# Kernel tuning notes

Hardware: AMD Instinct MI355X
Metric: run time of the kernel (lower is better)

## Reference

```python
"""Hybrid bidirectional encoder layer: a multi-head latent attention branch and a differential attention branch run in parallel on the same pre-RMSNormed input.

Each branch output is multiplied by its own SiLU gate path, projected to D_MODEL, and merged with per-channel sigmoid gates computed from the input. One output projection and a residual add follow. 16 learned meta tokens are prepended before the first layer and dropped at the end.

Inputs:  x (BATCH, SEQ, D_MODEL) float32, plus parameters (see setup_inputs).
Output:  (BATCH, SEQ, D_MODEL).
"""
import math
import jax, jax.numpy as jnp
from jax import lax
import numpy as np

D_MODEL = 2048
BATCH = 8
SEQ = 2048
DEPTH = 1

N_META = 16
Q_BLOCK = 128
EPS = 1e-6

MLA_HEADS = 16
MLA_Q_RANK = 768
MLA_KV_RANK = 512
MLA_NOPE = 128
MLA_ROPE = 64
MLA_V = 128
MLA_QK = MLA_NOPE + MLA_ROPE
MLA_WIDTH = MLA_HEADS * MLA_V
ROPE_THETA = 10000.0

DIFF_HEADS = 8
DIFF_QK = 128
DIFF_V = 2 * DIFF_QK
DIFF_WIDTH = DIFF_HEADS * DIFF_V
DIFF_QK_WIDTH = DIFF_HEADS * 2 * DIFF_QK

REL_BUCKETS = 32
REL_MAX_DIST = 128

IN_SPLITS = (MLA_Q_RANK, MLA_KV_RANK, MLA_ROPE, MLA_WIDTH,
             DIFF_QK_WIDTH, DIFF_QK_WIDTH, DIFF_WIDTH, DIFF_WIDTH,
             D_MODEL, D_MODEL)
IN_WIDTH = sum(IN_SPLITS)


def rmsnorm(x, g):
    xf = x.astype(jnp.float32)
    y = xf * lax.rsqrt(jnp.mean(xf * xf, axis=-1, keepdims=True) + EPS)
    return (y * g.astype(jnp.float32)).astype(x.dtype)


def apply_rope(x, pos):
    half = x.shape[-1] // 2
    inv = ROPE_THETA ** (-jnp.arange(half, dtype=jnp.float32) / half)
    ang = pos.astype(jnp.float32)[:, None] * inv[None, :]
    cos = jnp.cos(ang)[None, :, None, :]
    sin = jnp.sin(ang)[None, :, None, :]
    x1 = x[..., :half].astype(jnp.float32)
    x2 = x[..., half:].astype(jnp.float32)
    out = jnp.concatenate([x1 * cos - x2 * sin, x2 * cos + x1 * sin], axis=-1)
    return out.astype(x.dtype)


def t5_bucket(rel):
    nb = REL_BUCKETS // 2
    max_exact = nb // 2
    ret = jnp.where(rel > 0, nb, 0)
    n = jnp.abs(rel)
    nf = jnp.maximum(n, 1).astype(jnp.float32)
    large = max_exact + (jnp.log(nf / max_exact) / math.log(REL_MAX_DIST / max_exact)
                         * (nb - max_exact)).astype(jnp.int32)
    large = jnp.minimum(large, nb - 1)
    return ret + jnp.where(n < max_exact, n, large)


def _to_blocks(t, n_blk):
    pad = n_blk * Q_BLOCK - t.shape[1]
    t = jnp.pad(t, [(0, 0), (0, pad)] + [(0, 0)] * (t.ndim - 2))
    t = t.reshape((t.shape[0], n_blk, Q_BLOCK) + t.shape[2:])
    return jnp.moveaxis(t, 1, 0)


def _from_blocks(o, L):
    o = jnp.moveaxis(o, 0, 1)
    o = o.reshape((o.shape[0], -1) + o.shape[3:])
    return o[:, :L]


def mla_attention(q, k, v):
    L = q.shape[1]
    n_blk = -(-L // Q_BLOCK)
    scale = MLA_QK ** -0.5

    def body(qb):
        s = jnp.einsum("bqhd,bkhd->bhqk", qb, k, preferred_element_type=jnp.float32) * scale
        p = jax.nn.softmax(s, axis=-1).astype(v.dtype)
        return jnp.einsum("bhqk,bkhd->bqhd", p, v)

    return _from_blocks(lax.map(body, _to_blocks(q, n_blk)), L)


def diff_attention(q1, q2, k1, k2, v, lam, rel_bias):
    L = q1.shape[1]
    n_blk = -(-L // Q_BLOCK)
    scale = DIFF_QK ** -0.5
    kpos = jnp.arange(L, dtype=jnp.int32)
    qpos_blocks = jnp.arange(n_blk * Q_BLOCK, dtype=jnp.int32).reshape(n_blk, Q_BLOCK)

    def body(args):
        q1b, q2b, qpos = args
        bias = rel_bias[t5_bucket(kpos[None, :] - qpos[:, None])]
        bias = jnp.transpose(bias, (2, 0, 1)).astype(jnp.float32)[None]
        s1 = jnp.einsum("bqhd,bkhd->bhqk", q1b, k1, preferred_element_type=jnp.float32) * scale + bias
        s2 = jnp.einsum("bqhd,bkhd->bhqk", q2b, k2, preferred_element_type=jnp.float32) * scale + bias
        a = jax.nn.softmax(s1, axis=-1) - lam * jax.nn.softmax(s2, axis=-1)
        return jnp.einsum("bhqk,bkhd->bqhd", a.astype(v.dtype), v)

    out = lax.map(body, (_to_blocks(q1, n_blk), _to_blocks(q2, n_blk), qpos_blocks))
    return _from_blocks(out, L)


def hybrid_layer(h, pos, rel_bias, norm_in, w_in, q_a_norm, kv_a_norm, w_uq, w_ukv,
                 mla_q_norm, mla_k_norm, diff_q_norm, diff_k_norm, diff_lambda,
                 diff_subln, w_branch_a, w_branch_b, w_out, layer_idx):
    B, L, _ = h.shape
    u = rmsnorm(h, norm_in)
    proj = u @ w_in
    split_at = [int(i) for i in np.cumsum(IN_SPLITS)[:-1]]
    c_q, c_kv, k_rope, z_a, q_d, k_d, v_d, z_b, g_a, g_b = jnp.split(proj, split_at, axis=-1)

    q = (rmsnorm(c_q, q_a_norm) @ w_uq).reshape(B, L, MLA_HEADS, MLA_QK)
    kv = (rmsnorm(c_kv, kv_a_norm) @ w_ukv).reshape(B, L, MLA_HEADS, MLA_NOPE + MLA_V)
    k_nope, v_a = kv[..., :MLA_NOPE], kv[..., MLA_NOPE:]
    k_r = jnp.broadcast_to(k_rope[:, :, None, :], (B, L, MLA_HEADS, MLA_ROPE))
    k = jnp.concatenate([k_nope, k_r], axis=-1)
    q = rmsnorm(q, mla_q_norm)
    k = rmsnorm(k, mla_k_norm)
    q = jnp.concatenate([q[..., :MLA_NOPE], apply_rope(q[..., MLA_NOPE:], pos)], axis=-1)
    k = jnp.concatenate([k[..., :MLA_NOPE], apply_rope(k[..., MLA_NOPE:], pos)], axis=-1)
    o_a = mla_attention(q, k, v_a).reshape(B, L, MLA_WIDTH) * jax.nn.silu(z_a)

    q_d = rmsnorm(q_d.reshape(B, L, DIFF_HEADS, 2, DIFF_QK), diff_q_norm)
    k_d = rmsnorm(k_d.reshape(B, L, DIFF_HEADS, 2, DIFF_QK), diff_k_norm)
    v_d = v_d.reshape(B, L, DIFF_HEADS, DIFF_V)
    lam_init = 0.8 - 0.6 * math.exp(-0.3 * layer_idx)
    lv = diff_lambda.astype(jnp.float32)
    lam = jnp.exp(jnp.sum(lv[0] * lv[1])) - jnp.exp(jnp.sum(lv[2] * lv[3])) + lam_init
    o_b = diff_attention(q_d[..., 0, :], q_d[..., 1, :], k_d[..., 0, :], k_d[..., 1, :],
                         v_d, lam, rel_bias)
    o_b = rmsnorm(o_b, diff_subln) * (1.0 - lam_init)
    o_b = o_b.reshape(B, L, DIFF_WIDTH) * jax.nn.silu(z_b)

    m = jax.nn.sigmoid(g_a) * (o_a @ w_branch_a) + jax.nn.sigmoid(g_b) * (o_b @ w_branch_b)
    return h + m @ w_out


def setup_inputs(seed: int = 0) -> dict:
    key = jax.random.key(seed)
    ks = jax.random.split(key, 18)
    f32 = jnp.float32

    def nrm(k, shape, scale):
        return jax.random.normal(k, shape, f32) * scale

    def gain(k, shape):
        return 1.0 + 0.02 * jax.random.normal(k, shape, f32)

    Lr = DEPTH
    return {
        "x": nrm(ks[0], (BATCH, SEQ, D_MODEL), 1.0),
        "meta_tokens": nrm(ks[1], (N_META, D_MODEL), 1.0),
        "rel_bias": nrm(ks[2], (REL_BUCKETS, DIFF_HEADS), 0.5),
        "norm_in": gain(ks[3], (Lr, D_MODEL)),
        "w_in": nrm(ks[4], (Lr, D_MODEL, IN_WIDTH), D_MODEL ** -0.5),
        "q_a_norm": gain(ks[5], (Lr, MLA_Q_RANK)),
        "kv_a_norm": gain(ks[6], (Lr, MLA_KV_RANK)),
        "w_uq": nrm(ks[7], (Lr, MLA_Q_RANK, MLA_HEADS * MLA_QK), MLA_Q_RANK ** -0.5),
        "w_ukv": nrm(ks[8], (Lr, MLA_KV_RANK, MLA_HEADS * (MLA_NOPE + MLA_V)), MLA_KV_RANK ** -0.5),
        "mla_q_norm": gain(ks[9], (Lr, MLA_QK)),
        "mla_k_norm": gain(ks[10], (Lr, MLA_QK)),
        "diff_q_norm": gain(ks[11], (Lr, DIFF_QK)),
        "diff_k_norm": gain(ks[12], (Lr, DIFF_QK)),
        "diff_lambda": nrm(ks[13], (Lr, 4, DIFF_QK), 0.1),
        "diff_subln": gain(ks[14], (Lr, DIFF_V)),
        "w_branch_a": nrm(ks[15], (Lr, MLA_WIDTH, D_MODEL), MLA_WIDTH ** -0.5),
        "w_branch_b": nrm(ks[16], (Lr, DIFF_WIDTH, D_MODEL), DIFF_WIDTH ** -0.5),
        "w_out": nrm(ks[17], (Lr, D_MODEL, D_MODEL), D_MODEL ** -0.5),
    }


def reference(x, meta_tokens, rel_bias, norm_in, w_in, q_a_norm, kv_a_norm, w_uq, w_ukv,
              mla_q_norm, mla_k_norm, diff_q_norm, diff_k_norm, diff_lambda, diff_subln,
              w_branch_a, w_branch_b, w_out):
    B = x.shape[0]
    meta = jnp.broadcast_to(meta_tokens[None].astype(x.dtype), (B, N_META, x.shape[-1]))
    h = jnp.concatenate([meta, x], axis=1)
    pos = jnp.arange(h.shape[1], dtype=jnp.int32)
    for l in range(DEPTH):
        h = hybrid_layer(h, pos, rel_bias, norm_in[l], w_in[l], q_a_norm[l], kv_a_norm[l],
                         w_uq[l], w_ukv[l], mla_q_norm[l], mla_k_norm[l], diff_q_norm[l],
                         diff_k_norm[l], diff_lambda[l], diff_subln[l], w_branch_a[l],
                         w_branch_b[l], w_out[l], l)
    return h[:, N_META:]
```

## Files before the change

### kernel.hip

```cpp
#include <hip/hip_runtime.h>
#include <hip/hip_cooperative_groups.h>
#include <math.h>
#include <stdint.h>
#include <cstdio>
namespace mk {
namespace cg = cooperative_groups;
#define LAS __attribute__((address_space(3)))
typedef unsigned short bf16;
typedef short bf16x8 __attribute__((ext_vector_type(8)));
typedef short s16x4 __attribute__((ext_vector_type(4)));
typedef float f32x4 __attribute__((ext_vector_type(4)));
typedef float f32x2 __attribute__((ext_vector_type(2)));
typedef float f32x16 __attribute__((ext_vector_type(16)));
typedef unsigned u32x4 __attribute__((ext_vector_type(4)));
typedef unsigned u32x2 __attribute__((ext_vector_type(2)));
typedef __bf16 bf16x2_t __attribute__((ext_vector_type(2)));
typedef __attribute__((address_space(1))) float GF;

constexpr int DM = 2048, NBATCH = 8, SEQ = 2048, NMETA = 16;
constexpr int HB = 4, MH = HB * SEQ, MHK = MH + 256;
constexpr int NIN = 15872;
constexpr int INW = 15680;
constexpr float EPS = 1e-6f, LOG2E = 1.4426950408889634f;
constexpr float QS_MLA = 0.07216878364870322f * LOG2E;
constexpr float QS_DIFF = 0.08838834764831845f * LOG2E;
constexpr int NWAVES = 8, NTHREADS = 512;
constexpr int T_CQ = 0, T_CKV = 3, T_KR = 5, T_ZA = 6, T_QD = 14, T_KD = 22, T_VD = 30, T_ZB = 38, T_GA = 46, T_GB = 54, T_END = 62;

constexpr size_t al(size_t x) { return (x + 4095) / 4096 * 4096; }
constexpr size_t WS_WIN = 0;
constexpr size_t WS_WUQ = WS_WIN + al((size_t)NIN * 2048 * 2);
constexpr size_t WS_WUKV = WS_WUQ + al((size_t)4096 * 768 * 2);
constexpr size_t WS_WA = WS_WUKV + al((size_t)4096 * 512 * 2);
constexpr size_t WS_WB = WS_WA + al((size_t)2048 * 2048 * 2);
constexpr size_t WS_WO = WS_WB + al((size_t)2048 * 2048 * 2);
constexpr size_t WS_UMETA = WS_WO + al((size_t)2048 * 2048 * 2);
constexpr size_t WS_TAB = WS_UMETA + al((size_t)256 * 2048 * 2);
constexpr size_t TAB_COS = 0, TAB_SIN = (size_t)2064 * 32 * 4, TAB_BIAS = 2 * TAB_SIN, TAB_LAM = TAB_BIAS + 8 * 260 * 4;
constexpr size_t WS_CQ = WS_TAB + al(TAB_LAM + 64);
constexpr size_t WS_CKV = WS_CQ + al((size_t)MHK * 768 * 2);
constexpr size_t WS_KR = WS_CKV + al((size_t)MHK * 512 * 2);
constexpr size_t WS_SSP = WS_KR + al((size_t)MHK * 64 * 2);
constexpr size_t SZ_ACT = al((size_t)MHK * 2048 * 2);
constexpr size_t WS_ZA = WS_SSP + al((size_t)MHK * 16 * 4);
constexpr size_t WS_QD = WS_ZA + SZ_ACT, WS_KD = WS_QD + SZ_ACT, WS_VD = WS_KD + SZ_ACT, WS_ZB = WS_VD + SZ_ACT, WS_SA = WS_ZB + SZ_ACT, WS_SB = WS_SA + SZ_ACT;
constexpr size_t WS_QM = WS_SB + SZ_ACT;
constexpr size_t WS_KM = WS_QM + al((size_t)MHK * 3072 * 2);
constexpr size_t WS_VM = WS_KM + al((size_t)MHK * 3072 * 2);
constexpr size_t WS_END = WS_VM + SZ_ACT;
constexpr size_t WS_MB = WS_VM;
constexpr size_t O1S_BYTES = (size_t)256 * 8 * 32 * 256 * 4;
static_assert(WS_WUKV - WS_WIN >= O1S_BYTES, "O1 stash of half 1 overlays WIN_T|WUQ_T");
static_assert(WS_END <= (size_t)512 * 1024 * 1024, "workspace");

constexpr int LDS_RING = 0, RING_BYTES = 131072;
constexpr int LDS_X = RING_BYTES;
constexpr int LDS_X2 = LDS_X + 8192;
constexpr int LDS_WSC = LDS_X2 + 1024;
constexpr int LDS_WSS = LDS_WSC + 2048;
constexpr int LDS_BT = LDS_WSS + 1024;
constexpr int LDS_BYTES = 147456;

struct Params {
    const float* in[18];
    float* out; unsigned char* ws;
};

#define CAS __attribute__((address_space(4)))
typedef const float* cfp_t; typedef float* fp_t; typedef unsigned char* ucp_t;
__device__ __forceinline__ const float* kin(int k) { const volatile CAS cfp_t* kp = (const volatile CAS cfp_t*)__builtin_amdgcn_kernarg_segment_ptr(); return kp[k]; }
__device__ __forceinline__ float* kout() { const volatile CAS fp_t* kp = (const volatile CAS fp_t*)__builtin_amdgcn_kernarg_segment_ptr(); return kp[18]; }
__device__ __forceinline__ unsigned char* kws() { const volatile CAS ucp_t* kp = (const volatile CAS ucp_t*)__builtin_amdgcn_kernarg_segment_ptr(); return kp[19]; }
__device__ __forceinline__ unsigned char* wsp(unsigned char* ws, size_t off) { unsigned k = (unsigned)(off >> 12); asm volatile("" : "+s"(k)); return ws + ((size_t)k << 12); }
__device__ __forceinline__ unsigned cvtpk(float lo, float hi) { f32x2 v = {lo, hi}; bf16x2_t b = __builtin_convertvector(v, bf16x2_t); return __builtin_bit_cast(unsigned, b); }
__device__ __forceinline__ float bflo(unsigned u) { return __builtin_bit_cast(float, u << 16); }
__device__ __forceinline__ float bfhi(unsigned u) { return __builtin_bit_cast(float, u & 0xffff0000u); }
__device__ __forceinline__ float silu_f(float v) { return v * __builtin_amdgcn_rcpf(1.f + __expf(-v)); }
__device__ __forceinline__ float sigm_f(float v) { return __builtin_amdgcn_rcpf(1.f + __expf(-v)); }
__device__ __forceinline__ float wave_sum(float v) {
#pragma unroll
    for (int o = 1; o < 64; o <<= 1) v += __shfl_xor(v, o);
    return v;
}
__device__ __forceinline__ int crow(int r, int hi) { return (r & 3) + 8 * (r >> 2) + 4 * hi; }
__device__ __forceinline__ int opaque(int x) { asm volatile("" : "+v"(x)); return x; }
#define LDS_WAIT() asm volatile("s_waitcnt lgkmcnt(0)" ::: "memory")
#define SBAR() __builtin_amdgcn_sched_barrier(0)

constexpr int BM = 256, BK = 64, HALF = 128, HTB = HALF * BK * 2, NXCD = 8, WGM = 8;
__device__ __forceinline__ int lds_byte(int r, int c) { const int st = (r >> 4) * 2 + (c >> 5), rr = r & 15, cc = c & 31, ob = rr * 64 + cc * 2; return st * 1024 + (ob ^ (((ob >> 9) & 1) << 5)); }
__device__ __forceinline__ void stage_rc(int b, int& R, int& C) { const int st = b / 1024, sb = b % 1024, swz = sb ^ (((sb >> 9) & 1) << 5); R = (st >> 1) * 16 + swz / 64; C = (st & 1) * 32 + (swz % 64) / 2; }
__device__ __forceinline__ int perm32(int rho) { const int n = rho >> 4, i = rho & 15; return 8 * (i >> 2) + 4 * n + (i & 3); }

struct Unit { const char* A; const char* B; int pm, pn, kind; };
struct TileOrder {
    int nM, nN, nwg, G, c;
    __device__ void init(int nM_, int nN_, int G_, int c_) { nM = nM_; nN = nN_; nwg = nM * nN; G = G_; c = c_; }
    __device__ bool tile(int i, int& pm, int& pn) const {
        const long L = (long)i * G + c; if (L >= nwg) return false;
        int wgid = (int)L; { const int q = nwg / NXCD, r = nwg % NXCD, xcd = wgid % NXCD, off = wgid / NXCD; wgid = (xcd < r ? xcd * (q + 1) : r * (q + 1) + (xcd - r) * q) + off; }
        const int nig = WGM * nN, gid = wgid / nig, fm = gid * WGM, gsz = (nM - fm) < WGM ? (nM - fm) : WGM;
        pm = fm + ((wgid % nig) % gsz); pn = (wgid % nig) / gsz; return true;
    }
};

typedef f32x4 Acc[2][2][4][2];

template <class Epi, class Sched>
__device__ __forceinline__ void gemm_phase(LAS unsigned char* lds, const int lda, const int ldb, const int nt, const Sched& S, const Epi& E) {
    const int tid = opaque(threadIdx.x), wid = __builtin_amdgcn_readfirstlane(tid >> 6), lane = tid & 63, wr = wid >> 2, wc = wid & 3, fr = lane & 15, fq = lane >> 4;
    unsigned voffA[2], voffB[2];
#pragma unroll
    for (int i = 0; i < 2; ++i) { int R, C; stage_rc(tid * 16 + i * 8192, R, C); const int Rb = (R & ~31) + perm32(R & 31);
        voffA[i] = (unsigned)(R * lda + C) * 2u; voffB[i] = (unsigned)(Rb * ldb + C) * 2u; }
    const size_t kstep = (size_t)(BK * 2);
    const size_t hstepA = (size_t)HALF * lda * 2, hstepB = (size_t)HALF * ldb * 2;
    const unsigned ldsw = (unsigned)wid * 1024u;
    const int aoff = lds_byte(wr * 64 + fr, fq * 8), boff = lds_byte(wc * 32 + fr, fq * 8);
#define PG8_SA(b, h) (((b) * 2 + (h)) * HTB)
#define PG8_SB(b, h) ((4 + (b) * 2 + (h)) * HTB)
// ... 249 lines not shown
        if (hf == 0) X2[rr] = sr;
        float ss[2][4][2]; tile_half_ss(acc, lds, wr, wc, fr, fq, ss);
        const f32x4 g0 = *(const f32x4*)(gk + colw), g1 = *(const f32x4*)(gk + colw + 4);
        bf16* kdst = (bf16*)(wsp(ws, WS_KM)); bf16* vdst = (bf16*)(wsp(ws, WS_VM));
#pragma unroll
        for (int ai = 0; ai < 2; ++ai)
#pragma unroll
            for (int m = 0; m < 4; ++m) { const int trow = ai * 128 + wr * 64 + m * 16 + fr; const int row = u.pm * 256 + trow;
                const float rs = __builtin_amdgcn_rsqf((ss[ai][m][0] + X2[trow]) * (1.f / 192.f) + EPS);
                *(u32x4*)(kdst + (size_t)row * 3072 + h * 192 + colw) = pack8(acc[ai][0][m][0] * g0 * rs, acc[ai][0][m][1] * g1 * rs);
                *(u32x4*)(vdst + (size_t)row * 2048 + h * 128 + colw) = pack8(acc[ai][1][m][0], acc[ai][1][m][1]); }
        { const LAS float* X = (const LAS float*)(lds + LDS_X); const f32x4 pv = *(const LAS f32x4*)(X + (rr * 2 + 0) * 4);
          const float rs = __builtin_amdgcn_rsqf(((pv[0] + pv[1]) + (pv[2] + pv[3]) + sr) * (1.f / 192.f) + EPS);
          const int pos = (u.pm < 32) ? NMETA + (rrow & (SEQ - 1)) : (rr < NMETA ? rr : 0);
          const float* ctab = (const float*)(wsp(ws, WS_TAB) + TAB_COS) + pos * 32; const float* stab = (const float*)(wsp(ws, WS_TAB) + TAB_SIN) + pos * 32;
#pragma unroll
          for (int j = 0; j < 4; ++j) { const int g = hf * 4 + j; const int i0 = 4 * g;
              const f32x4 c = *(const f32x4*)(ctab + i0), s = *(const f32x4*)(stab + i0), gg1 = *(const f32x4*)(gk + 128 + i0), gg2 = *(const f32x4*)(gk + 160 + i0);
              f32x4 x1 = {bflo(kv[j][0]), bfhi(kv[j][0]), bflo(kv[j][1]), bfhi(kv[j][1])}, x2 = {bflo(kv[j][2]), bfhi(kv[j][2]), bflo(kv[j][3]), bfhi(kv[j][3])};
              x1 = x1 * gg1 * rs; x2 = x2 * gg2 * rs;
              *(u32x4*)(kdst + (size_t)rrow * 3072 + h * 192 + 128 + g * 8) = pack8(x1 * c - x2 * s, x2 * c + x1 * s); } }
        return false;
    }
};
struct SchedP2KV {
    TileOrder T; const char* CKV; const char* W;
    __device__ __forceinline__ bool next(int i, Unit& u) const {
        int pm, pn; if (!T.tile(i, pm, pn)) return false;
        u.pm = pm; u.pn = pn; u.kind = 0; u.A = CKV + (size_t)pm * 256 * 512 * 2; u.B = W + (size_t)pn * 256 * 512 * 2; return true;
    }
};

struct EpiP4 {
    unsigned char* ws;
    __device__ __forceinline__ bool operator()(Acc& acc, const Unit& u, int wr, int wc, int fr, int fq, LAS unsigned char* lds) const {
        fr = opaque(fr); fq = opaque(fq);
        const int row0 = u.pm * 256 + wr * 64 + fr; const int col0 = u.pn * 256 + wc * 32 + 8 * fq;
        const bf16* sa = (const bf16*)(wsp(ws, WS_SA)); const bf16* sb = (const bf16*)(wsp(ws, WS_SB)); bf16* mb = (bf16*)(wsp(ws, WS_MB));
#pragma unroll
        for (int ai = 0; ai < 2; ++ai)
#pragma unroll
            for (int m = 0; m < 4; ++m) { const int row = row0 + ai * 128 + m * 16;
#pragma unroll
                for (int bj = 0; bj < 2; ++bj) { const size_t off = (size_t)row * 2048 + col0 + bj * 128;
                    const u32x4 b = *(const u32x4*)(sb + off);
                    const f32x4 b0 = {bflo(b[0]), bfhi(b[0]), bflo(b[1]), bfhi(b[1])}, b1 = {bflo(b[2]), bfhi(b[2]), bflo(b[3]), bfhi(b[3])};
                    if (u.kind == 0) { const u32x4 a = *(const u32x4*)(sa + off);
                        const f32x4 a0 = {bflo(a[0]), bfhi(a[0]), bflo(a[1]), bfhi(a[1])}, a1 = {bflo(a[2]), bfhi(a[2]), bflo(a[3]), bfhi(a[3])};
#pragma unroll
                        for (int e = 0; e < 4; ++e) { acc[ai][bj][m][0][e] *= a0[e] * __builtin_amdgcn_rcpf(b0[e]); acc[ai][bj][m][1][e] *= a1[e] * __builtin_amdgcn_rcpf(b1[e]); } }
                    else *(u32x4*)(mb + off) = pack8(acc[ai][bj][m][0] * b0, acc[ai][bj][m][1] * b1); } }
        return u.kind == 0;
    }
};
struct SchedP4 {
    TileOrder T; const char* OA; const char* OB; const char* WA; const char* WB;
    __device__ __forceinline__ bool next(int i, Unit& u) const {
        int pm, pn; if (!T.tile(i >> 1, pm, pn)) return false;
        u.pm = pm; u.pn = pn; u.kind = i & 1;
        u.A = ((i & 1) ? OB : OA) + (size_t)pm * 256 * 2048 * 2; u.B = ((i & 1) ? WB : WA) + (size_t)pn * 256 * 2048 * 2; return true;
    }
};
struct EpiP5 {
    const float* x; float* out;
    __device__ __forceinline__ bool operator()(Acc& acc, const Unit& u, int wr, int wc, int fr, int fq, LAS unsigned char* lds) const {
        fr = opaque(fr); fq = opaque(fq);
        const int row0 = u.pm * 256 + wr * 64 + fr; const int col0 = u.pn * 256 + wc * 32 + 8 * fq;
#pragma unroll
        for (int ai = 0; ai < 2; ++ai)
#pragma unroll
            for (int m = 0; m < 4; ++m) { const int row = row0 + ai * 128 + m * 16;
#pragma unroll
                for (int bj = 0; bj < 2; ++bj) { const size_t off = (size_t)row * 2048 + col0 + bj * 128;
                    const f32x4 x0 = *(const f32x4*)(x + off), x1 = *(const f32x4*)(x + off + 4);
                    *(f32x4*)(out + off) = x0 + acc[ai][bj][m][0]; *(f32x4*)(out + off + 4) = x1 + acc[ai][bj][m][1]; } }
        return false;
    }
};
struct SchedP5 {
    TileOrder T; const char* MB; const char* WO;
    __device__ __forceinline__ bool next(int i, Unit& u) const {
        int pm, pn; if (!T.tile(i, pm, pn)) return false;
        u.pm = pm; u.pn = pn; u.kind = 0; u.A = MB + (size_t)pm * 256 * 2048 * 2; u.B = WO + (size_t)pn * 256 * 2048 * 2; return true;
    }
};

constexpr float NEGBIG = -1e30f;
constexpr float THR_L2 = 8.f * LOG2E;
template <int NCB> __device__ __forceinline__ int v_st(int k, int c) { const int kk = (k & ~0xC) | ((k & 4) << 1) | ((k & 8) >> 1); return ((kk >> 3) * NCB + (c >> 5)) * 512 + ((kk & 7) * 32 + (c & 31)) * 2; }
__device__ __forceinline__ int v_rd_base(int lane) { return ((lane & 3) << 3) | (((lane >> 2) & 3) << 6) | (((lane >> 4) & 1) << 5) | (((lane >> 5) & 1) << 8); }
template <int OFF> __device__ __forceinline__ s16x4 tr_read(int vb) { s16x4 r; asm volatile("ds_read_b64_tr_b16 %0, %1 offset:%2" : "=&v"(r) : "v"(vb), "i"(OFF) : "memory"); return r; }
template <int D0, int NCB> __device__ __forceinline__ void pv_one(f32x16& od, int vb, bf16x8 pa0, bf16x8 pa1, bf16x8 pa2, bf16x8 pa3) {
    constexpr int KS = NCB * 1024, HF = NCB * 512;
// ... 74 lines not shown
        { auto rr = __builtin_amdgcn_permlane32_swap(__float_as_uint(pmax), __float_as_uint(pmax), false, false); pmax = fmaxf(__uint_as_float(rr[0]), __uint_as_float(rr[1])); } \
        float alpha = 1.f; \
        if (!__all(pmax - m_reg <= THR_L2)) { const float mn = fmaxf(m_reg, pmax); alpha = __builtin_amdgcn_exp2f(m_reg - mn); m_reg = mn; \
            if (hi == 0) al_l[r32] = alpha; asm volatile("s_waitcnt lgkmcnt(0)" ::: "memory"); \
            _Pragma("unroll") for (int d = 0; d < ND0; ++d) \
                _Pragma("unroll") for (int r = 0; r < 16; ++r) o[d][r] *= al_l[crow(r, hi)]; } \
        float ps = 0.f; \
        _Pragma("unroll") for (int r = 0; r < 16; ++r) { p0[r] = __builtin_amdgcn_exp2f(p0[r] - m_reg); ps += p0[r]; } \
        _Pragma("unroll") for (int r = 0; r < 16; ++r) { p1[r] = __builtin_amdgcn_exp2f(p1[r] - m_reg); ps += p1[r]; } \
        { auto rr = __builtin_amdgcn_permlane32_swap(__float_as_uint(ps), __float_as_uint(ps), false, false); ps = __uint_as_float(rr[0]) + __uint_as_float(rr[1]); } \
        l_reg = l_reg * alpha + ps; \
        bf16x8 pa0, pa1, pa2, pa3; \
        PK4(p0, 0, pa0); PK4(p0, 8, pa1); PK4(p1, 0, pa2); PK4(p1, 8, pa3); \
        SBAR(); \
        PV<DV>::run(o, vb0 + (B_) * VB, pa0, pa1, pa2, pa3); } while (0)
#define XSTEP(META_, TR_, B_) STEP(META_, TR_, B_)
    DMA(0, 0); __syncthreads();
    DMA(1, 1); XSTEP(true, 0, 0); __syncthreads();
#pragma unroll 1
    for (int t = 1; t < 33; t += 2) {
        DMA(t + 1, 0); XSTEP(false, t - 1, 1); __syncthreads();
        if (t + 2 < 33) DMA(t + 2, 1);
        XSTEP(false, t, 0); __syncthreads();
    }
#undef XSTEP
#undef STEP
#undef PK4
#undef LOADK
#undef MMAK
#undef DMA
    l_out = l_reg;
}

__device__ __forceinline__ void mla_unit(unsigned char* ws, int bl, int h, int qb, LAS unsigned char* ldsb) {
    const int tid = opaque(threadIdx.x); int lane = tid & 63, r32 = lane & 31, hi = lane >> 5; const int wid = __builtin_amdgcn_readfirstlane(tid >> 6);
    char* lds = (char*)ldsb; float* wsc = (float*)(lds + LDS_WSC) + wid * 64;
    const size_t rb = (size_t)bl * SEQ; const int q0 = qb * 256;
    const bf16* QM = (const bf16*)(wsp(ws, WS_QM)); const bf16* KM = (const bf16*)(wsp(ws, WS_KM)); const bf16* VM = (const bf16*)(wsp(ws, WS_VM));
    f32x16 o[4]; float l;
    attn_pass<192, 128, false>(o, l, QM + (rb + q0) * 3072 + h * 192, 3072, KM + rb * 3072 + h * 192, KM + (size_t)MH * 3072 + h * 192, 3072,
                               VM + rb * 2048 + h * 128, VM + (size_t)MH * 2048 + h * 128, 2048, q0, ldsb);
    lane = opaque(lane); r32 = lane & 31; hi = lane >> 5;
    if (hi == 0) wsc[r32] = l; LDS_WAIT();
    bf16* stg = (bf16*)(lds + wid * 8192);
#pragma unroll
    for (int r = 0; r < 16; ++r) { const float rl = __builtin_amdgcn_rcpf(wsc[crow(r, hi)]); const int orow = crow(r, hi);
#pragma unroll
        for (int d0 = 0; d0 < 4; ++d0) { const unsigned w = cvtpk(o[d0][r] * rl, 0.f); stg[orow * 128 + d0 * 32 + r32] = (bf16)(w & 0xffffu); } }
    LDS_WAIT();
    bf16* zp = (bf16*)(wsp(ws, WS_ZA)) + (rb + q0 + wid * 32 + (lane >> 4)) * 2048 + h * 128 + (lane & 15) * 8; const bf16* sp = stg + (lane >> 4) * 128 + (lane & 15) * 8;
#pragma unroll
    for (int i = 0; i < 8; ++i, zp += 4 * 2048, sp += 4 * 128) { asm volatile("" : "+v"(zp));
        const u32x4 s = *(const u32x4*)sp; const u32x4 z = *(const u32x4*)zp; u32x4 w;
#pragma unroll
        for (int e = 0; e < 4; ++e) w[e] = cvtpk(bflo(s[e]) * bflo(z[e]), bfhi(s[e]) * bfhi(z[e]));
        *(u32x4*)zp = w; }
    __syncthreads();
}
__device__ __forceinline__ void diff_unit(unsigned char* ws, float* o1s, const float* subln, int bl, int h, int qb, LAS unsigned char* ldsb) {
    const int tid = opaque(threadIdx.x); int lane = tid & 63, r32 = lane & 31, hi = lane >> 5; const int wid = __builtin_amdgcn_readfirstlane(tid >> 6);
    char* lds = (char*)ldsb; float* wsc = (float*)(lds + LDS_WSC) + wid * 64; float* wss = (float*)(lds + LDS_WSS) + wid * 32;
    const size_t rb = (size_t)bl * SEQ; const int q0 = qb * 256;
    const bf16* QD = (const bf16*)(wsp(ws, WS_QD)); const bf16* KD = (const bf16*)(wsp(ws, WS_KD)); const bf16* VD = (const bf16*)(wsp(ws, WS_VD));
    { float* bt = (float*)(lds + LDS_BT); const float* src = (const float*)(wsp(ws, WS_TAB) + TAB_BIAS) + h * 260; for (int i = tid; i < 257; i += NTHREADS) bt[i] = src[i]; }
    __syncthreads();
    const float lam = *(const float*)(wsp(ws, WS_TAB) + TAB_LAM);
#pragma unroll 1
    for (int pass = 0; pass < 4; ++pass) {
        const int mp = pass >> 1, vh = pass & 1;
        f32x16 o[4]; float l;
        attn_pass<128, 128, true>(o, l, QD + (rb + q0) * 2048 + h * 256 + mp * 128, 2048, KD + rb * 2048 + h * 256 + mp * 128, KD + (size_t)MH * 2048 + h * 256 + mp * 128, 2048,
                                  VD + rb * 2048 + h * 256 + vh * 128, VD + (size_t)MH * 2048 + h * 256 + vh * 128, 2048, q0, ldsb);
        lane = opaque(lane); r32 = lane & 31; hi = lane >> 5;
        if (hi == 0) wsc[r32] = l; LDS_WAIT();
        GF* st = (GF*)o1s + ((size_t)blockIdx.x * 8 + wid) * (32 * 256) + vh * 128 + r32;
        if (mp == 0) {
#pragma unroll
            for (int r = 0; r < 16; ++r) { const float rl = __builtin_amdgcn_rcpf(wsc[crow(r, hi)]); GF* sp = st + crow(r, hi) * 256;
#pragma unroll
                for (int d0 = 0; d0 < 4; ++d0) sp[d0 * 32] = o[d0][r] * rl; }
        } else {
#pragma unroll
            for (int r = 0; r < 16; ++r) { const float rl = __builtin_amdgcn_rcpf(wsc[crow(r, hi)]); GF* sp = st + crow(r, hi) * 256; float sq = 0.f;
#pragma unroll
                for (int d0 = 0; d0 < 4; ++d0) { const float y = sp[d0 * 32] - lam * (o[d0][r] * rl); sp[d0 * 32] = y; sq += y * y; }
                sq += __shfl_xor(sq, 1); sq += __shfl_xor(sq, 2); sq += __shfl_xor(sq, 4); sq += __shfl_xor(sq, 8); sq += __shfl_xor(sq, 16);
                if (r32 == 0) { if (vh == 0) wss[crow(r, hi)] = sq; else wss[crow(r, hi)] += sq; } }
        }
        asm volatile("s_waitcnt vmcnt(0) lgkmcnt(0)" ::: "memory");
    }
    { const GF* yp = (const GF*)o1s + ((size_t)blockIdx.x * 8 + wid) * (32 * 256) + (lane >> 5) * 256 + (lane & 31) * 8;
      bf16* zp = (bf16*)(wsp(ws, WS_ZB)) + (rb + q0 + wid * 32 + (lane >> 5)) * 2048 + h * 256 + (lane & 31) * 8;
      const f32x4 g0 = *(const f32x4*)(subln + (lane & 31) * 8), g1 = *(const f32x4*)(subln + (lane & 31) * 8 + 4);
#pragma unroll 4
      for (int i = 0; i < 16; ++i, zp += 2 * 2048, yp += 2 * 256) {
          const float rsn = __builtin_amdgcn_rsqf(wss[2 * i + (lane >> 5)] * (1.f / 256.f) + EPS) * 0.8f;
          const f32x4 y0 = *(const __attribute__((address_space(1))) f32x4*)yp, y1 = *(const __attribute__((address_space(1))) f32x4*)(yp + 4); const u32x4 z = *(const u32x4*)zp; u32x4 w;
          w[0] = cvtpk(y0[0] * rsn * g0[0] * bflo(z[0]), y0[1] * rsn * g0[1] * bfhi(z[0])); w[1] = cvtpk(y0[2] * rsn * g0[2] * bflo(z[1]), y0[3] * rsn * g0[3] * bfhi(z[1]));
          w[2] = cvtpk(y1[0] * rsn * g1[0] * bflo(z[2]), y1[1] * rsn * g1[1] * bfhi(z[2])); w[3] = cvtpk(y1[2] * rsn * g1[2] * bflo(z[3]), y1[3] * rsn * g1[3] * bfhi(z[3]));
          *(u32x4*)zp = w; } }
    __syncthreads();
}

template <class Map>
__device__ __forceinline__ void transpose_item(const float* __restrict__ W, int Nsrc, int K, bf16* __restrict__ WT, LAS float* scr, int item, int lane, const float* __restrict__ gain, Map map) {
    const int nkb = K / 64, nb = item / nkb, kb = item % nkb, k0 = 64 * kb, n0 = 32 * nb;
    const int sc = map(n0 + (lane & 31));
#pragma unroll 8
    for (int i = 0; i < 32; ++i) { const int kk = 2 * i + (lane >> 5); float v = (sc >= 0) ? W[(size_t)(k0 + kk) * Nsrc + sc] : 0.f; if (gain) v *= gain[k0 + kk]; scr[kk * 33 + (lane & 31)] = v; }
    LDS_WAIT(); asm volatile("" ::: "memory");
    const int c = lane & 7;
#pragma unroll
    for (int j = 0; j < 4; ++j) { const int n = (lane >> 3) + 8 * j; const LAS float* s = scr + (8 * c) * 33 + n;
        u32x4 o; o.x = cvtpk(s[0 * 33], s[1 * 33]); o.y = cvtpk(s[2 * 33], s[3 * 33]); o.z = cvtpk(s[4 * 33], s[5 * 33]); o.w = cvtpk(s[6 * 33], s[7 * 33]);
        *(u32x4*)(WT + (size_t)(n0 + n) * K + k0 + 8 * c) = o; }
    LDS_WAIT(); asm volatile("" ::: "memory");
}
__device__ __forceinline__ int rope_orig(int c) { return 32 * ((c >> 2) & 1) + 4 * (c >> 3) + (c & 3); }
struct MapWin { __device__ int operator()(int n) const { if (n < 1280) return n; if (n < 1536) { const int c = n - 1280; return c < 64 ? 1280 + rope_orig(c) : -1; } return n - 192; } };
struct MapWuq { __device__ int operator()(int n) const { const int h = n >> 8, c = n & 255; if (c < 128) return h * 192 + c; if (c < 192) return h * 192 + 128 + rope_orig(c - 128); return -1; } };
struct MapId { __device__ int operator()(int n) const { return n; } };

__device__ __forceinline__ int t5_bucket(int rel) {
    const int n = rel < 0 ? -rel : rel; int b;
    if (n < 8) b = n; else b = 8 + (n >= 12) + (n >= 16) + (n >= 23) + (n >= 32) + (n >= 46) + (n >= 64) + (n >= 91);
    return b + (rel > 0 ? 16 : 0);
}
__device__ __forceinline__ void rms_row_bf16(const float* __restrict__ xrow, const float* __restrict__ g, bf16* __restrict__ orow, int lane) {
    u32x2* o8 = (u32x2*)orow + lane;
    if (!xrow) {
#pragma unroll
        for (int j = 0; j < 8; ++j) o8[64 * j] = (u32x2){0u, 0u};
        return; }
// ... 14 lines not shown
    constexpr int NITEMS = I_WIN + I_WUQ + I_WUKV + 3 * I_SQ;
    for (int it = gw; it < NITEMS; it += NGW) {
        int r = it;
        if (r < I_WIN) { transpose_item(kin(4), INW, 2048, (bf16*)(wsp(ws, WS_WIN)), scr, r, lane, nullptr, MapWin()); continue; } r -= I_WIN;
        if (r < I_WUQ) { transpose_item(kin(7), 3072, 768, (bf16*)(wsp(ws, WS_WUQ)), scr, r, lane, kin(5), MapWuq()); continue; } r -= I_WUQ;
        if (r < I_WUKV) { transpose_item(kin(8), 4096, 512, (bf16*)(wsp(ws, WS_WUKV)), scr, r, lane, kin(6), MapId()); continue; } r -= I_WUKV;
        if (r < I_SQ) { transpose_item(kin(15), 2048, 2048, (bf16*)(wsp(ws, WS_WA)), scr, r, lane, nullptr, MapId()); continue; } r -= I_SQ;
        if (r < I_SQ) { transpose_item(kin(16), 2048, 2048, (bf16*)(wsp(ws, WS_WB)), scr, r, lane, nullptr, MapId()); continue; } r -= I_SQ;
        transpose_item(kin(17), 2048, 2048, (bf16*)(wsp(ws, WS_WO)), scr, r, lane, nullptr, MapId());
    }
    bf16* ureal = (bf16*)((unsigned char*)kout() + (size_t)64 * 1024 * 1024); bf16* umeta = (bf16*)(wsp(ws, WS_UMETA));
    for (int m = gw; m < NBATCH * SEQ + 256; m += NGW) {
        if (m < NBATCH * SEQ) rms_row_bf16(kin(0) + (size_t)m * DM, kin(3), ureal + (size_t)m * DM, lane);
        else { const int j = m - NBATCH * SEQ; rms_row_bf16(j < NMETA ? kin(1) + (size_t)j * DM : nullptr, kin(3), umeta + (size_t)j * DM, lane); }
    }
    const int gt = vcu * NTHREADS + tid, NGT = G * NTHREADS;
    float* ctab = (float*)(wsp(ws, WS_TAB) + TAB_COS); float* stab = (float*)(wsp(ws, WS_TAB) + TAB_SIN); float* btab = (float*)(wsp(ws, WS_TAB) + TAB_BIAS);
    for (int i = gt; i < 2064 * 32; i += NGT) { const int pos = i >> 5, k = i & 31; const float inv = powf(10000.f, -(float)k / 32.f); const float ang = (float)pos * inv; ctab[i] = cosf(ang); stab[i] = sinf(ang); }
    for (int i = gt; i < 8 * 257; i += NGT) { const int h = i / 257, j = i % 257; btab[h * 260 + j] = kin(2)[t5_bucket(j - 128) * 8 + h] * LOG2E; }
    if (vcu == 0 && wave == 0) { const float* dl = kin(13);
        float a = dl[lane] * dl[128 + lane] + dl[64 + lane] * dl[192 + lane], b = dl[256 + lane] * dl[384 + lane] + dl[320 + lane] * dl[448 + lane];
        a = wave_sum(a); b = wave_sum(b); if (lane == 0) *(float*)(wsp(ws, WS_TAB) + TAB_LAM) = __expf(a) - __expf(b) + 0.2f; }
}

#ifndef MK_PH_LO
#define MK_PH_LO 0
#define MK_PH_HI 99
#endif
#ifndef MK_ONLY
#define MK_ON(n) 1
#else
#define MK_ON(n) (MK_ONLY == (n))
#endif
#define WSL() kws()
template <int half> __device__ __forceinline__ void run_half(LAS unsigned char* lds, cg::grid_group& grid, int G, int bx, int vcu) {
        unsigned char* ws;
        ws = WSL(); if (MK_ON(1)) { SchedP1 S; S.T.init(33, 62, G, bx); S.U = (const char*)kout() + (size_t)64 * 1024 * 1024 + (size_t)half * MH * 2048 * 2; S.Umeta = (const char*)(wsp(ws, WS_UMETA)); S.W = (const char*)(wsp(ws, WS_WIN));
          EpiP1 E{ws, kin(11), kin(12)};
          gemm_phase(lds, 2048, 2048, 32, S, E); }
        grid.sync();
        ws = WSL(); if (MK_ON(2)) { SchedP2Q S; S.T.init(32, 16, G, bx); S.CQ = (const char*)(wsp(ws, WS_CQ)); S.W = (const char*)(wsp(ws, WS_WUQ)); EpiP2Q E{ws, kin(9)};
          gemm_phase(lds, 768, 768, 12, S, E); }
        ws = WSL(); if (MK_ON(3)) { SchedP2KV S; S.T.init(33, 16, G, bx); S.CKV = (const char*)(wsp(ws, WS_CKV)); S.W = (const char*)(wsp(ws, WS_WUKV)); EpiP2KV E{ws, kin(10)};
          gemm_phase(lds, 512, 512, 8, S, E); }
        grid.sync();
        ws = WSL(); { const int x = vcu >> 5, v = vcu & 31;
          float* o1s = half == 0 ? kout() : (float*)(wsp(ws, WS_WIN));
          if (G == 256) {
              if (MK_ON(4)) for (int i = 0; i < 2; ++i) { const int pair = 8 * x + 4 * i + (v >> 3); mla_unit(ws, pair >> 4, pair & 15, v & 7, lds); }
              if (MK_ON(5)) { const int pair = 4 * x + (v >> 3); diff_unit(ws, o1s, kin(14), pair >> 3, pair & 7, v & 7, lds); }
          } else {
              if (MK_ON(4)) for (int uidx = bx; uidx < 512; uidx += G) mla_unit(ws, uidx >> 7, (uidx >> 3) & 15, uidx & 7, lds);
              if (MK_ON(5)) for (int uidx = bx; uidx < 256; uidx += G) diff_unit(ws, o1s, kin(14), uidx >> 6, (uidx >> 3) & 7, uidx & 7, lds);
          } }
        grid.sync();
        ws = WSL(); if (MK_ON(6)) { SchedP4 S; S.T.init(32, 8, G, bx); S.OA = (const char*)(wsp(ws, WS_ZA)); S.OB = (const char*)(wsp(ws, WS_ZB)); S.WA = (const char*)(wsp(ws, WS_WA)); S.WB = (const char*)(wsp(ws, WS_WB));
          EpiP4 E{ws}; gemm_phase(lds, 2048, 2048, 32, S, E); }
        grid.sync();
        ws = WSL(); if (MK_ON(7)) { SchedP5 S; S.T.init(32, 8, G, bx); S.MB = (const char*)(wsp(ws, WS_MB)); S.WO = (const char*)(wsp(ws, WS_WO));
          EpiP5 E{kin(0) + (size_t)half * MH * DM, kout() + (size_t)half * MH * DM}; gemm_phase(lds, 2048, 2048, 32, S, E); }
    }
__global__ void __launch_bounds__(NTHREADS, 2) mega(Params p) {
    extern __shared__ __attribute__((aligned(16))) unsigned char lds_raw[];
    LAS unsigned char* lds = (LAS unsigned char*)lds_raw;
    cg::grid_group grid = cg::this_grid();
    const int G = gridDim.x, bx = blockIdx.x; const int vcu = (G % 8 == 0) ? (bx % 8) * (G / 8) + bx / 8 : bx;
    if (MK_ON(0)) p0_prologue(lds, vcu, G);
    grid.sync();
    run_half<0>(lds, grid, G, bx, vcu);
    run_half<1>(lds, grid, G, bx, vcu);
}
}
extern "C" void kernel_launch(void* const* d_in, const int* in_sizes, int n_in, void* d_out, int out_size, void* d_ws, size_t ws_size, hipStream_t stream) {
    static int grid_blocks = 0;
    if (!grid_blocks) {
        int dev = 0, cus = 0, per_cu = 0;
        (void)hipGetDevice(&dev);
        (void)hipDeviceGetAttribute(&cus, hipDeviceAttributeMultiprocessorCount, dev);
        (void)hipFuncSetAttribute((const void*)mk::mega, hipFuncAttributeMaxDynamicSharedMemorySize, mk::LDS_BYTES);
        (void)hipOccupancyMaxActiveBlocksPerMultiprocessor(&per_cu, (const void*)mk::mega, mk::NTHREADS, mk::LDS_BYTES);
        if (per_cu < 1) per_cu = 1;
        grid_blocks = cus * per_cu;
        if (ws_size < mk::WS_END) { fprintf(stderr, "kernel_launch: workspace too small: %zu < %zu\n", ws_size, (size_t)mk::WS_END); grid_blocks = -1; }
    }
    if (grid_blocks < 0) return;
    mk::Params p{};
    for (int i = 0; i < 18; ++i) p.in[i] = (const float*)d_in[i];
    p.out = (float*)d_out; p.ws = (unsigned char*)d_ws;
    void* args[] = {&p};
    hipError_t e = hipLaunchCooperativeKernel((const void*)mk::mega, dim3(grid_blocks), dim3(mk::NTHREADS), args, mk::LDS_BYTES, stream);
    if (e != hipSuccess) fprintf(stderr, "cooperative launch failed: %s (grid %d)\n", hipGetErrorString(e), grid_blocks);
}
```

Baseline: 3.147 ms.

## Replace cooperative grid.sync with hierarchical per-XCD atomic barrier

Swaps the cooperative-groups grid syncs between phases for a two-level barrier. Blocks first count in per-XCD counters in a zeroed control region of the workspace, then one leader per XCD joins a top-level counter, which is meant to cut cross-die atomic traffic and barrier latency. It also adds debug and repeat hooks (a dbg kernel argument and MK_REPEAT loops) that change nothing by default. The cost is a memset on every launch, plus a spin-wait timeout path that could break out early and give wrong results.

```diff
diff --git a/kernel.hip b/kernel.hip
--- a/kernel.hip
+++ b/kernel.hip
@@ -51,7 +51,8 @@
 constexpr size_t WS_MB = WS_VM;
 constexpr size_t O1S_BYTES = (size_t)256 * 8 * 32 * 256 * 4;
 static_assert(WS_WUKV - WS_WIN >= O1S_BYTES, "O1 stash of half 1 overlays WIN_T|WUQ_T");
-static_assert(WS_END <= (size_t)512 * 1024 * 1024, "workspace");
+constexpr size_t WS_CTL = WS_END, CTL_BYTES = 65536;
+static_assert(WS_CTL + CTL_BYTES <= (size_t)512 * 1024 * 1024, "workspace");
 
 constexpr int LDS_RING = 0, RING_BYTES = 131072;
 constexpr int LDS_X = RING_BYTES;
@@ -59,11 +60,13 @@
 constexpr int LDS_WSC = LDS_X2 + 1024;
 constexpr int LDS_WSS = LDS_WSC + 2048;
 constexpr int LDS_BT = LDS_WSS + 1024;
+constexpr int LDS_MISC = LDS_BT + 1056;
 constexpr int LDS_BYTES = 147456;
 
 struct Params {
     const float* in[18];
     float* out; unsigned char* ws;
+    int dbg, pad;
 };
 
 #define CAS __attribute__((address_space(4)))
@@ -72,6 +75,7 @@
 __device__ __forceinline__ float* kout() { const volatile CAS fp_t* kp = (const volatile CAS fp_t*)__builtin_amdgcn_kernarg_segment_ptr(); return kp[18]; }
 __device__ __forceinline__ unsigned char* kws() { const volatile CAS ucp_t* kp = (const volatile CAS ucp_t*)__builtin_amdgcn_kernarg_segment_ptr(); return kp[19]; }
 __device__ __forceinline__ unsigned char* wsp(unsigned char* ws, size_t off) { unsigned k = (unsigned)(off >> 12); asm volatile("" : "+s"(k)); return ws + ((size_t)k << 12); }
+__device__ __forceinline__ int kdbg() { const volatile CAS int* kp = (const volatile CAS int*)__builtin_amdgcn_kernarg_segment_ptr(); return kp[40]; }
 __device__ __forceinline__ unsigned cvtpk(float lo, float hi) { f32x2 v = {lo, hi}; bf16x2_t b = __builtin_convertvector(v, bf16x2_t); return __builtin_bit_cast(unsigned, b); }
 __device__ __forceinline__ float bflo(unsigned u) { return __builtin_bit_cast(float, u << 16); }
 __device__ __forceinline__ float bfhi(unsigned u) { return __builtin_bit_cast(float, u & 0xffff0000u); }
@@ -86,6 +90,67 @@
 __device__ __forceinline__ int opaque(int x) { asm volatile("" : "+v"(x)); return x; }
 #define LDS_WAIT() asm volatile("s_waitcnt lgkmcnt(0)" ::: "memory")
 #define SBAR() __builtin_amdgcn_sched_barrier(0)
+
+
+#define XB_TMO      128
+#define XB_XCNT(j)  (256  + 64 * (j))
+#define XB_XSUB(j)  (1280 + 64 * (j))
+#define XB_XGEN(j)  (2304 + 64 * (j))
+#define XB_TOP      3328
+#define XB_TOPGEN   3392
+#define XB_SPIN_CAP (1u << 22)
+__device__ __forceinline__ unsigned xb_ld(unsigned* p)              { return __hip_atomic_load(p, __ATOMIC_RELAXED, __HIP_MEMORY_SCOPE_AGENT); }
+__device__ __forceinline__ unsigned xb_add(unsigned* p, unsigned v) { return __hip_atomic_fetch_add(p, v, __ATOMIC_RELAXED, __HIP_MEMORY_SCOPE_AGENT); }
+__device__ __forceinline__ unsigned xb_xcc_id() { return (unsigned)__builtin_amdgcn_s_getreg((3 << 11) | 20) & 0xFu; }
+#define XB_SPIN(cond, bar) do { unsigned _sp = 0; while (cond) { __builtin_amdgcn_s_sleep(1); \
+    if ((++_sp & 255u) == 0u) { if (xb_ld(&(bar)[XB_TMO])) break; if (_sp > XB_SPIN_CAP) { atomicAdd(&(bar)[XB_TMO], 1u); break; } } } } while (0)
+struct XcdBarrier { unsigned* bar; unsigned x; volatile LAS unsigned* st; };
+__device__ __forceinline__ XcdBarrier xcd_barrier_post(unsigned* bar, volatile LAS unsigned* st) {
+    XcdBarrier b; b.bar = bar; b.x = xb_xcc_id(); b.st = st;
+    if (threadIdx.x == 0) (void)xb_add(&bar[XB_XCNT(b.x)], 1u);
+    return b;
+}
+__device__ __forceinline__ void xcd_barrier_complete(unsigned* bar, unsigned x, unsigned& nloc, unsigned& nx) {
+    const unsigned G = gridDim.x * gridDim.y * gridDim.z;
+    unsigned sum, cnt, mine, sp = 0u;
+    for (;;) {
+        sum = 0u; cnt = 0u; mine = 0u;
+#pragma unroll
+        for (unsigned j = 0; j < 16; ++j) { const unsigned c = xb_ld(&bar[XB_XCNT(j)]); sum += c; cnt += (c > 0u) ? 1u : 0u; mine = (j == x) ? c : mine; }
+        if (sum == G) break;
+        __builtin_amdgcn_s_sleep(1);
+        if ((++sp & 255u) == 0u) { if (xb_ld(&bar[XB_TMO])) break; if (sp > XB_SPIN_CAP) { atomicAdd(&bar[XB_TMO], 1u); break; } }
+    }
+    nloc = mine > 0u ? mine : 1u; nx = cnt > 0u ? cnt : 1u;
+}
+__device__ __forceinline__ void xcd_barrier(const XcdBarrier& b) {
+    asm volatile("s_waitcnt vmcnt(0)" ::: "memory");
+    __syncthreads();
+    if (threadIdx.x == 0) {
+        unsigned* bar = b.bar;
+        __builtin_amdgcn_s_waitcnt(0);
+        unsigned nloc = b.st[0], nx = b.st[1];
+        if (nloc == 0u) { xcd_barrier_complete(bar, b.x, nloc, nx); b.st[0] = nloc; b.st[1] = nx; }
+        const unsigned old = xb_add(&bar[XB_XSUB(b.x)], 1u);
+        const unsigned gen = old / nloc;
+        if (old + 1u == (gen + 1u) * nloc) {
+            __builtin_amdgcn_fence(__ATOMIC_RELEASE, "agent");
+            asm volatile("s_waitcnt vmcnt(0)" ::: "memory");
+            const unsigned og = xb_add(&bar[XB_TOP], 1u);
+            const unsigned tg = og / nx;
+            if (og + 1u == (tg + 1u) * nx) xb_add(&bar[XB_TOPGEN], 1u);
+            else XB_SPIN(xb_ld(&bar[XB_TOPGEN]) == tg, bar);
+            __builtin_amdgcn_fence(__ATOMIC_ACQUIRE, "agent");
+            xb_add(&bar[XB_XGEN(b.x)], 1u);
+            asm volatile("s_waitcnt vmcnt(0)" ::: "memory");
+        } else {
+            XB_SPIN(xb_ld(&bar[XB_XGEN(b.x)]) == gen, bar);
+            __builtin_amdgcn_fence(__ATOMIC_ACQUIRE, "agent");
+            asm volatile("s_waitcnt vmcnt(0)" ::: "memory");
+        }
+    }
+    __syncthreads();
+}
 
 constexpr int BM = 256, BK = 64, HALF = 128, HTB = HALF * BK * 2, NXCD = 8, WGM = 8;
 __device__ __forceinline__ int lds_byte(int r, int c) { const int st = (r >> 4) * 2 + (c >> 5), rr = r & 15, cc = c & 31, ob = rr * 64 + cc * 2; return st * 1024 + (ob ^ (((ob >> 9) & 1) << 5)); }
@@ -401,7 +466,7 @@
 };
 
 struct EpiP4 {
-    unsigned char* ws;
+    unsigned char* ws; int dbg;
     __device__ __forceinline__ bool operator()(Acc& acc, const Unit& u, int wr, int wc, int fr, int fq, LAS unsigned char* lds) const {
         fr = opaque(fr); fq = opaque(fq);
         const int row0 = u.pm * 256 + wr * 64 + fr; const int col0 = u.pn * 256 + wc * 32 + 8 * fq;
@@ -416,18 +481,20 @@
                     const f32x4 b0 = {bflo(b[0]), bfhi(b[0]), bflo(b[1]), bfhi(b[1])}, b1 = {bflo(b[2]), bfhi(b[2]), bflo(b[3]), bfhi(b[3])};
                     if (u.kind == 0) { const u32x4 a = *(const u32x4*)(sa + off);
                         const f32x4 a0 = {bflo(a[0]), bfhi(a[0]), bflo(a[1]), bfhi(a[1])}, a1 = {bflo(a[2]), bfhi(a[2]), bflo(a[3]), bfhi(a[3])};
-#pragma unroll
-                        for (int e = 0; e < 4; ++e) { acc[ai][bj][m][0][e] *= a0[e] * __builtin_amdgcn_rcpf(b0[e]); acc[ai][bj][m][1][e] *= a1[e] * __builtin_amdgcn_rcpf(b1[e]); } }
+                        if (dbg == 1) { *(u32x4*)(mb + off) = pack8(acc[ai][bj][m][0] * a0, acc[ai][bj][m][1] * a1); } else {
+#pragma unroll
+                        for (int e = 0; e < 4; ++e) { acc[ai][bj][m][0][e] *= a0[e] * __builtin_amdgcn_rcpf(b0[e]); acc[ai][bj][m][1][e] *= a1[e] * __builtin_amdgcn_rcpf(b1[e]); } } }
                     else *(u32x4*)(mb + off) = pack8(acc[ai][bj][m][0] * b0, acc[ai][bj][m][1] * b1); } }
-        return u.kind == 0;
+        return u.kind == 0 && dbg != 1;
     }
 };
 struct SchedP4 {
-    TileOrder T; const char* OA; const char* OB; const char* WA; const char* WB;
+    TileOrder T; const char* OA; const char* OB; const char* WA; const char* WB; int dbg;
     __device__ __forceinline__ bool next(int i, Unit& u) const {
-        int pm, pn; if (!T.tile(i >> 1, pm, pn)) return false;
-        u.pm = pm; u.pn = pn; u.kind = i & 1;
-        u.A = ((i & 1) ? OB : OA) + (size_t)pm * 256 * 2048 * 2; u.B = ((i & 1) ? WB : WA) + (size_t)pn * 256 * 2048 * 2; return true;
+        int pm, pn; const int ti = dbg ? i : (i >> 1), kd = dbg ? (dbg - 1) : (i & 1);
+        if (!T.tile(ti, pm, pn)) return false;
+        u.pm = pm; u.pn = pn; u.kind = kd;
+        u.A = (kd ? OB : OA) + (size_t)pm * 256 * 2048 * 2; u.B = (kd ? WB : WA) + (size_t)pn * 256 * 2048 * 2; return true;
     }
 };
 struct EpiP5 {
@@ -568,7 +635,7 @@
     l_out = l_reg;
 }
 
-__device__ __forceinline__ void mla_unit(unsigned char* ws, int bl, int h, int qb, LAS unsigned char* ldsb) {
+__device__ __forceinline__ void mla_unit(unsigned char* ws, int bl, int h, int qb, LAS unsigned char* ldsb, bool nostore = false) {
     const int tid = opaque(threadIdx.x); int lane = tid & 63, r32 = lane & 31, hi = lane >> 5; const int wid = __builtin_amdgcn_readfirstlane(tid >> 6);
     char* lds = (char*)ldsb; float* wsc = (float*)(lds + LDS_WSC) + wid * 64;
     const size_t rb = (size_t)bl * SEQ; const int q0 = qb * 256;
@@ -590,10 +657,10 @@
         const u32x4 s = *(const u32x4*)sp; const u32x4 z = *(const u32x4*)zp; u32x4 w;
 #pragma unroll
         for (int e = 0; e < 4; ++e) w[e] = cvtpk(bflo(s[e]) * bflo(z[e]), bfhi(s[e]) * bfhi(z[e]));
-        *(u32x4*)zp = w; }
+        if (!nostore) *(u32x4*)zp = w; }
     __syncthreads();
 }
-__device__ __forceinline__ void diff_unit(unsigned char* ws, float* o1s, const float* subln, int bl, int h, int qb, LAS unsigned char* ldsb) {
+__device__ __forceinline__ void diff_unit(unsigned char* ws, float* o1s, const float* subln, int bl, int h, int qb, LAS unsigned char* ldsb, bool nostore = false) {
     const int tid = opaque(threadIdx.x); int lane = tid & 63, r32 = lane & 31, hi = lane >> 5; const int wid = __builtin_amdgcn_readfirstlane(tid >> 6);
     char* lds = (char*)ldsb; float* wsc = (float*)(lds + LDS_WSC) + wid * 64; float* wss = (float*)(lds + LDS_WSS) + wid * 32;
     const size_t rb = (size_t)bl * SEQ; const int q0 = qb * 256;
@@ -634,7 +701,7 @@
           const f32x4 y0 = *(const __attribute__((address_space(1))) f32x4*)yp, y1 = *(const __attribute__((address_space(1))) f32x4*)(yp + 4); const u32x4 z = *(const u32x4*)zp; u32x4 w;
           w[0] = cvtpk(y0[0] * rsn * g0[0] * bflo(z[0]), y0[1] * rsn * g0[1] * bfhi(z[0])); w[1] = cvtpk(y0[2] * rsn * g0[2] * bflo(z[1]), y0[3] * rsn * g0[3] * bfhi(z[1]));
           w[2] = cvtpk(y1[0] * rsn * g1[0] * bflo(z[2]), y1[1] * rsn * g1[1] * bfhi(z[2])); w[3] = cvtpk(y1[2] * rsn * g1[2] * bflo(z[3]), y1[3] * rsn * g1[3] * bfhi(z[3]));
-          *(u32x4*)zp = w; } }
+          if (!nostore) *(u32x4*)zp = w; } }
     __syncthreads();
 }
 
@@ -715,43 +782,51 @@
 #else
 #define MK_ON(n) (MK_ONLY == (n))
 #endif
+#ifndef MK_REPEAT
+#define MK_REPEAT -1
+#endif
+#define MK_REP(n) ((MK_REPEAT == (n)) ? 2 : ((n) == 9 ? 0 : 1))
 #define WSL() kws()
-template <int half> __device__ __forceinline__ void run_half(LAS unsigned char* lds, cg::grid_group& grid, int G, int bx, int vcu) {
+template <int half> __device__ __forceinline__ void run_half(LAS unsigned char* lds, const XcdBarrier& xb, int G, int bx, int vcu) {
         unsigned char* ws;
-        ws = WSL(); if (MK_ON(1)) { SchedP1 S; S.T.init(33, 62, G, bx); S.U = (const char*)kout() + (size_t)64 * 1024 * 1024 + (size_t)half * MH * 2048 * 2; S.Umeta = (const char*)(wsp(ws, WS_UMETA)); S.W = (const char*)(wsp(ws, WS_WIN));
+        for (int rep = 0; rep < MK_REP(1); ++rep) { ws = WSL(); if (MK_ON(1)) { SchedP1 S; S.T.init(33, 62, G, bx); S.U = (const char*)kout() + (size_t)64 * 1024 * 1024 + (size_t)half * MH * 2048 * 2; S.Umeta = (const char*)(wsp(ws, WS_UMETA)); S.W = (const char*)(wsp(ws, WS_WIN));
           EpiP1 E{ws, kin(11), kin(12)};
-          gemm_phase(lds, 2048, 2048, 32, S, E); }
-        grid.sync();
-        ws = WSL(); if (MK_ON(2)) { SchedP2Q S; S.T.init(32, 16, G, bx); S.CQ = (const char*)(wsp(ws, WS_CQ)); S.W = (const char*)(wsp(ws, WS_WUQ)); EpiP2Q E{ws, kin(9)};
+          gemm_phase(lds, 2048, 2048, 32, S, E); } }
+        xcd_barrier(xb);
+        for (int rep = 0; rep < MK_REP(2); ++rep) { ws = WSL(); if (MK_ON(2)) { SchedP2Q S; S.T.init(32, 16, G, bx); S.CQ = (const char*)(wsp(ws, WS_CQ)); S.W = (const char*)(wsp(ws, WS_WUQ)); EpiP2Q E{ws, kin(9)};
           gemm_phase(lds, 768, 768, 12, S, E); }
         ws = WSL(); if (MK_ON(3)) { SchedP2KV S; S.T.init(33, 16, G, bx); S.CKV = (const char*)(wsp(ws, WS_CKV)); S.W = (const char*)(wsp(ws, WS_WUKV)); EpiP2KV E{ws, kin(10)};
-          gemm_phase(lds, 512, 512, 8, S, E); }
-        grid.sync();
-        ws = WSL(); { const int x = vcu >> 5, v = vcu & 31;
+          gemm_phase(lds, 512, 512, 8, S, E); } }
+        xcd_barrier(xb);
+        for (int rep = 0; rep < MK_REP(3); ++rep) { const bool ns = (rep + 1 < MK_REP(3)); ws = WSL(); { const int x = vcu >> 5, v = vcu & 31;
           float* o1s = half == 0 ? kout() : (float*)(wsp(ws, WS_WIN));
           if (G == 256) {
-              if (MK_ON(4)) for (int i = 0; i < 2; ++i) { const int pair = 8 * x + 4 * i + (v >> 3); mla_unit(ws, pair >> 4, pair & 15, v & 7, lds); }
-              if (MK_ON(5)) { const int pair = 4 * x + (v >> 3); diff_unit(ws, o1s, kin(14), pair >> 3, pair & 7, v & 7, lds); }
+              if (MK_ON(4)) for (int i = 0; i < 2; ++i) { const int pair = 8 * x + 4 * i + (v >> 3); mla_unit(ws, pair >> 4, pair & 15, v & 7, lds, ns); }
+              if (MK_ON(5)) { const int pair = 4 * x + (v >> 3); diff_unit(ws, o1s, kin(14), pair >> 3, pair & 7, v & 7, lds, ns); }
           } else {
-              if (MK_ON(4)) for (int uidx = bx; uidx < 512; uidx += G) mla_unit(ws, uidx >> 7, (uidx >> 3) & 15, uidx & 7, lds);
-              if (MK_ON(5)) for (int uidx = bx; uidx < 256; uidx += G) diff_unit(ws, o1s, kin(14), uidx >> 6, (uidx >> 3) & 7, uidx & 7, lds);
-          } }
-        grid.sync();
-        ws = WSL(); if (MK_ON(6)) { SchedP4 S; S.T.init(32, 8, G, bx); S.OA = (const char*)(wsp(ws, WS_ZA)); S.OB = (const char*)(wsp(ws, WS_ZB)); S.WA = (const char*)(wsp(ws, WS_WA)); S.WB = (const char*)(wsp(ws, WS_WB));
-          EpiP4 E{ws}; gemm_phase(lds, 2048, 2048, 32, S, E); }
-        grid.sync();
-        ws = WSL(); if (MK_ON(7)) { SchedP5 S; S.T.init(32, 8, G, bx); S.MB = (const char*)(wsp(ws, WS_MB)); S.WO = (const char*)(wsp(ws, WS_WO));
-          EpiP5 E{kin(0) + (size_t)half * MH * DM, kout() + (size_t)half * MH * DM}; gemm_phase(lds, 2048, 2048, 32, S, E); }
+              if (MK_ON(4)) for (int uidx = bx; uidx < 512; uidx += G) mla_unit(ws, uidx >> 7, (uidx >> 3) & 15, uidx & 7, lds, ns);
+              if (MK_ON(5)) for (int uidx = bx; uidx < 256; uidx += G) diff_unit(ws, o1s, kin(14), uidx >> 6, (uidx >> 3) & 7, uidx & 7, lds, ns);
+          } } }
+        xcd_barrier(xb);
+        for (int rep = 0; rep < MK_REP(6); ++rep) { ws = WSL(); if (MK_ON(6)) { SchedP4 S; S.T.init(32, 8, G, bx); S.OA = (const char*)(wsp(ws, WS_ZA)); S.OB = (const char*)(wsp(ws, WS_ZB)); S.WA = (const char*)(wsp(ws, WS_WA)); S.WB = (const char*)(wsp(ws, WS_WB)); S.dbg = kdbg();
+          EpiP4 E{ws, kdbg()}; gemm_phase(lds, 2048, 2048, 32, S, E); } }
+        xcd_barrier(xb);
+        for (int rep = 0; rep < MK_REP(7); ++rep) { ws = WSL(); if (MK_ON(7)) { SchedP5 S; S.T.init(32, 8, G, bx); S.MB = (const char*)(wsp(ws, WS_MB)); S.WO = (const char*)(wsp(ws, WS_WO));
+          EpiP5 E{kin(0) + (size_t)half * MH * DM, kout() + (size_t)half * MH * DM}; gemm_phase(lds, 2048, 2048, 32, S, E); } }
     }
 __global__ void __launch_bounds__(NTHREADS, 2) mega(Params p) {
     extern __shared__ __attribute__((aligned(16))) unsigned char lds_raw[];
     LAS unsigned char* lds = (LAS unsigned char*)lds_raw;
     cg::grid_group grid = cg::this_grid();
     const int G = gridDim.x, bx = blockIdx.x; const int vcu = (G % 8 == 0) ? (bx % 8) * (G / 8) + bx / 8 : bx;
-    if (MK_ON(0)) p0_prologue(lds, vcu, G);
+    if (threadIdx.x < 2) ((LAS unsigned*)(lds + LDS_MISC))[threadIdx.x] = 0u;
+    __syncthreads();
+    const XcdBarrier xb = xcd_barrier_post((unsigned*)(kws() + WS_CTL) + 4096, (volatile LAS unsigned*)(lds + LDS_MISC));
+    for (int rep = 0; rep < MK_REP(0); ++rep) { if (MK_ON(0)) p0_prologue(lds, vcu, G); }
     grid.sync();
-    run_half<0>(lds, grid, G, bx, vcu);
-    run_half<1>(lds, grid, G, bx, vcu);
+    for (int rep = 0; rep < MK_REP(9); ++rep) xcd_barrier(xb);
+    run_half<0>(lds, xb, G, bx, vcu);
+    run_half<1>(lds, xb, G, bx, vcu);
 }
 }
 extern "C" void kernel_launch(void* const* d_in, const int* in_sizes, int n_in, void* d_out, int out_size, void* d_ws, size_t ws_size, hipStream_t stream) {
@@ -764,9 +839,10 @@
         (void)hipOccupancyMaxActiveBlocksPerMultiprocessor(&per_cu, (const void*)mk::mega, mk::NTHREADS, mk::LDS_BYTES);
         if (per_cu < 1) per_cu = 1;
         grid_blocks = cus * per_cu;
-        if (ws_size < mk::WS_END) { fprintf(stderr, "kernel_launch: workspace too small: %zu < %zu\n", ws_size, (size_t)mk::WS_END); grid_blocks = -1; }
+        if (ws_size < mk::WS_CTL + mk::CTL_BYTES) { fprintf(stderr, "kernel_launch: workspace too small: %zu < %zu\n", ws_size, (size_t)mk::WS_END); grid_blocks = -1; }
     }
     if (grid_blocks < 0) return;
+    (void)hipMemsetAsync((char*)d_ws + mk::WS_CTL, 0, mk::CTL_BYTES, stream);
     mk::Params p{};
     for (int i = 0; i < 18; ++i) p.in[i] = (const float*)d_in[i];
     p.out = (float*)d_out; p.ws = (unsigned char*)d_ws;
```

Result: faster. 3.003 ms (-4.6%).
